# Kernel optimization log

Hardware: AMD Instinct MI355X
Metric: run time of the kernel (lower is better)

## Reference

```python
"""Hybrid bidirectional encoder layer: parallel head groups (RG-LRU | Fourier) inside a macaron SwiGLU pair.

Inputs: x (BATCH, SEQ, D_MODEL) float32 plus learned parameters (per-layer ones stacked on a leading DEPTH axis).
Output: (BATCH, SEQ, D_MODEL). Sixteen learned meta tokens are prepended (total length SEQ + N_META), pass
through every mixer as ordinary leading tokens, and are dropped from the output.
"""
import jax, jax.numpy as jnp
from jax import lax

D_MODEL = 1024
BATCH = 2
SEQ = 8192
DEPTH = 1

N_META = 16
D_MIX = D_MODEL
LRU_WIDTH = D_MIX // 2
LRU_HEADS = 8
LRU_HEAD_DIM = LRU_WIDTH // LRU_HEADS
RG_LRU_C = 8.0
CONV_WIDTH = 4
CONV_LEFT = 2
FOURIER_WIDTH = D_MIX - LRU_WIDTH
FOURIER_GROUPS = 8
FOURIER_GROUP_DIM = FOURIER_WIDTH // FOURIER_GROUPS
D_IN_PROJ = 2 * LRU_WIDTH + FOURIER_WIDTH
D_FF = 2816
EPS = 1e-6


def rms_norm(x, g):
    xf = x.astype(jnp.float32)
    y = xf * lax.rsqrt(jnp.mean(xf * xf, axis=-1, keepdims=True) + EPS)
    return (y * g.astype(jnp.float32)).astype(x.dtype)


def swiglu(h, w_in, w_out):
    gate, up = jnp.split(h @ w_in, 2, axis=-1)
    return (jax.nn.silu(gate) * up) @ w_out


def centred_depthwise_conv(x, w, b):
    T = x.shape[1]
    xp = jnp.pad(x, ((0, 0), (CONV_LEFT, CONV_WIDTH - 1 - CONV_LEFT), (0, 0)))
    out = xp[:, 0:T] * w[0]
    for k in range(1, CONV_WIDTH):
        out = out + xp[:, k:k + T] * w[k]
    return out + b


def linear_recurrence(a, b):
    def combine(l, r):
        return (l[0] * r[0], r[0] * l[1] + r[1])
    _, h = lax.associative_scan(combine, (a, b), axis=1)
    return h


def block_diag(x, w, b):
    B, T, _ = x.shape
    H, Dh, _ = w.shape
    y = jnp.einsum('bthi,hij->bthj', x.reshape(B, T, H, Dh), w)
    return y.reshape(B, T, H * Dh) + b


def rg_lru(xc, wa, ba, wx, bx, lam):
    r = jax.nn.sigmoid(block_diag(xc, wa, ba))
    i = jax.nn.sigmoid(block_diag(xc, wx, bx))
    log_a = -RG_LRU_C * r * jax.nn.softplus(-lam)
    a = jnp.exp(log_a)
    mult = jnp.sqrt(-jnp.expm1(2.0 * log_a))
    return linear_recurrence(a, mult * (i * xc))


def fourier_mix(v, w, b):
    B, T, _ = v.shape
    vg = v.astype(jnp.float32).reshape(B, T, FOURIER_GROUPS, FOURIER_GROUP_DIM)
    f = jnp.fft.fft2(vg, axes=(1, 3), norm='ortho').real
    y = jnp.einsum('btgi,gij->btgj', f, w.astype(jnp.float32))
    return y.reshape(B, T, FOURIER_WIDTH) + b.astype(jnp.float32)


def setup_inputs(seed: int = 0) -> dict:
    key = jax.random.key(seed)
    ks = jax.random.split(key, 32)
    nrm = lambda k, shape, scale: jax.random.normal(k, shape, jnp.float32) * scale
    gain = lambda k, shape: 1.0 + 0.02 * jax.random.normal(k, shape, jnp.float32)

    def lru_lambda(k):
        ac = jax.random.uniform(k, (DEPTH, LRU_WIDTH), jnp.float32, 0.9, 0.999)
        a = ac ** (1.0 / RG_LRU_C)
        return jnp.log(a) - jnp.log1p(-a)

    hd = LRU_HEAD_DIM ** -0.5
    return {
        "x": nrm(ks[0], (BATCH, SEQ, D_MODEL), 1.0),
        "meta_tokens": nrm(ks[1], (N_META, D_MODEL), 1.0),
        "norm_ffn1": gain(ks[2], (DEPTH, D_MODEL)),
        "w_ffn1_in": nrm(ks[3], (DEPTH, D_MODEL, 2 * D_FF), D_MODEL ** -0.5),
        "w_ffn1_out": nrm(ks[4], (DEPTH, D_FF, D_MODEL), D_FF ** -0.5),
        "norm_mix": gain(ks[5], (DEPTH, D_MODEL)),
        "w_in": nrm(ks[6], (DEPTH, D_MODEL, D_IN_PROJ), D_MODEL ** -0.5),
        "conv_w": nrm(ks[7], (DEPTH, CONV_WIDTH, LRU_WIDTH), CONV_WIDTH ** -0.5),
        "conv_b": nrm(ks[8], (DEPTH, LRU_WIDTH), 0.02),
        "lru_wa_fwd": nrm(ks[9], (DEPTH, LRU_HEADS, LRU_HEAD_DIM, LRU_HEAD_DIM), hd),
        "lru_ba_fwd": nrm(ks[10], (DEPTH, LRU_WIDTH), 0.02),
        "lru_wx_fwd": nrm(ks[11], (DEPTH, LRU_HEADS, LRU_HEAD_DIM, LRU_HEAD_DIM), hd),
        "lru_bx_fwd": nrm(ks[12], (DEPTH, LRU_WIDTH), 0.02),
        "lru_lambda_fwd": lru_lambda(ks[13]),
        "lru_wa_bwd": nrm(ks[14], (DEPTH, LRU_HEADS, LRU_HEAD_DIM, LRU_HEAD_DIM), hd),
        "lru_ba_bwd": nrm(ks[15], (DEPTH, LRU_WIDTH), 0.02),
        "lru_wx_bwd": nrm(ks[16], (DEPTH, LRU_HEADS, LRU_HEAD_DIM, LRU_HEAD_DIM), hd),
        "lru_bx_bwd": nrm(ks[17], (DEPTH, LRU_WIDTH), 0.02),
        "lru_lambda_bwd": lru_lambda(ks[18]),
        "fourier_w": nrm(ks[19], (DEPTH, FOURIER_GROUPS, FOURIER_GROUP_DIM, FOURIER_GROUP_DIM), FOURIER_GROUP_DIM ** -0.5),
        "fourier_b": nrm(ks[20], (DEPTH, FOURIER_WIDTH), 0.02),
        "norm_lru_out": gain(ks[21], (DEPTH, LRU_WIDTH)),
        "norm_fourier_out": gain(ks[22], (DEPTH, FOURIER_WIDTH)),
        "w_out": nrm(ks[23], (DEPTH, D_MIX, D_MODEL), D_MIX ** -0.5),
        "norm_ffn2": gain(ks[24], (DEPTH, D_MODEL)),
        "w_ffn2_in": nrm(ks[25], (DEPTH, D_MODEL, 2 * D_FF), D_MODEL ** -0.5),
        "w_ffn2_out": nrm(ks[26], (DEPTH, D_FF, D_MODEL), D_FF ** -0.5),
        "norm_final": gain(ks[27], (D_MODEL,)),
    }


def reference(x, meta_tokens, norm_ffn1, w_ffn1_in, w_ffn1_out, norm_mix, w_in, conv_w, conv_b,
              lru_wa_fwd, lru_ba_fwd, lru_wx_fwd, lru_bx_fwd, lru_lambda_fwd,
              lru_wa_bwd, lru_ba_bwd, lru_wx_bwd, lru_bx_bwd, lru_lambda_bwd,
              fourier_w, fourier_b, norm_lru_out, norm_fourier_out, w_out,
              norm_ffn2, w_ffn2_in, w_ffn2_out, norm_final):
    B = x.shape[0]
    meta = jnp.broadcast_to(meta_tokens.astype(x.dtype)[None], (B, N_META, D_MODEL))
    h = jnp.concatenate([meta, x], axis=1)

    for l in range(DEPTH):
        h = h + 0.5 * swiglu(rms_norm(h, norm_ffn1[l]), w_ffn1_in[l], w_ffn1_out[l])

        u = rms_norm(h, norm_mix[l]) @ w_in[l]
        lru_x = u[..., :LRU_WIDTH]
        lru_gate = u[..., LRU_WIDTH:2 * LRU_WIDTH]
        four_v = u[..., 2 * LRU_WIDTH:]

        xc = centred_depthwise_conv(lru_x, conv_w[l], conv_b[l]).astype(jnp.float32)
        h_fwd = rg_lru(xc, lru_wa_fwd[l].astype(jnp.float32), lru_ba_fwd[l].astype(jnp.float32),
                       lru_wx_fwd[l].astype(jnp.float32), lru_bx_fwd[l].astype(jnp.float32),
                       lru_lambda_fwd[l].astype(jnp.float32))
        h_bwd = jnp.flip(rg_lru(jnp.flip(xc, axis=1), lru_wa_bwd[l].astype(jnp.float32),
                                lru_ba_bwd[l].astype(jnp.float32), lru_wx_bwd[l].astype(jnp.float32),
                                lru_bx_bwd[l].astype(jnp.float32), lru_lambda_bwd[l].astype(jnp.float32)), axis=1)
        y_lru = (h_fwd + h_bwd) * jax.nn.gelu(lru_gate.astype(jnp.float32))
        y_lru = rms_norm(y_lru, norm_lru_out[l]).astype(h.dtype)

        y_four = rms_norm(fourier_mix(four_v, fourier_w[l], fourier_b[l]), norm_fourier_out[l]).astype(h.dtype)

        h = h + jnp.concatenate([y_lru, y_four], axis=-1) @ w_out[l]

        h = h + 0.5 * swiglu(rms_norm(h, norm_ffn2[l]), w_ffn2_in[l], w_ffn2_out[l])

    return rms_norm(h, norm_final)[:, N_META:]
```

## Files before the change

kernel.hip:

```cpp
#include <hip/hip_runtime.h>
#include <cstdio>
#include <cstdint>
#include <cmath>
namespace pg8 {
#define PG8_LAS __attribute__((address_space(3)))
typedef unsigned short bf16_t;
typedef short bf16x8 __attribute__((ext_vector_type(8)));
typedef float f32x4 __attribute__((ext_vector_type(4)));
typedef unsigned u32x4 __attribute__((ext_vector_type(4)));
constexpr int BM = 256, BK = 64, HALF = 128, HTB = HALF * BK * 2  , STAGE_BYTES = 8 * HTB, NXCD = 8, WGM = 8;

__host__ __device__ __forceinline__ int lds_byte(int r, int c) { const int st = (r >> 4) * 2 + (c >> 5), rr = r & 15, cc = c & 31, ob = rr * 64 + cc * 2; return st * 1024 + (ob ^ (((ob >> 9) & 1) << 5)); }
__host__ __device__ __forceinline__ void stage_rc(int b, int& R, int& C) { const int st = b / 1024, sb = b % 1024, swz = sb ^ (((sb >> 9) & 1) << 5); R = (st >> 1) * 16 + swz / 64; C = (st & 1) * 32 + (swz % 64) / 2; }
__host__ __device__ __forceinline__ int perm32(int rho) { const int n = rho >> 4, i = rho & 15; return 8 * (i >> 2) + 4 * n + (i & 3); }

struct Unit { int pm, pn; };
struct Gemm { const bf16_t* A; const bf16_t* Bt; int M, N, K; };

struct StaticOrder {
    int nM, nN, nwg, G, c;
    __host__ __device__ void init(int M, int N, int G_, int c_) { nM = M / BM; nN = N / BM; nwg = nM * nN; G = G_; c = c_; }
    __host__ __device__ bool next(int i, Unit& u) const {
        const long L = (long)i * G + c; if (L >= nwg) return false;
        int wgid = (int)L; { const int q = nwg / NXCD, r = nwg % NXCD, xcd = wgid % NXCD, off = wgid / NXCD; wgid = (xcd < r ? xcd * (q + 1) : r * (q + 1) + (xcd - r) * q) + off; }
// ... 247 lines not shown

#define XB_TMO      128
#define XB_XCNT(j)  (256  + 64 * (j))
#define XB_XSUB(j)  (1280 + 64 * (j))
#define XB_XGEN(j)  (2304 + 64 * (j))
#define XB_TOP      3328
#define XB_TOPGEN   3392
#define XCD_BAR_WORDS 3456
#define XB_SPIN_CAP (1u << 18)

__device__ __forceinline__ unsigned xb_ld(unsigned* p)              { return __hip_atomic_load(p, __ATOMIC_RELAXED, __HIP_MEMORY_SCOPE_AGENT); }
__device__ __forceinline__ unsigned xb_add(unsigned* p, unsigned v) { return __hip_atomic_fetch_add(p, v, __ATOMIC_RELAXED, __HIP_MEMORY_SCOPE_AGENT); }
__device__ __forceinline__ unsigned xb_xcc_id() { return (unsigned)__builtin_amdgcn_s_getreg((3 << 11) | 20) & 0xFu; }
#define XB_SPIN(cond, bar) do { unsigned _sp = 0; while (cond) { __builtin_amdgcn_s_sleep(1); \
    if ((++_sp & 255u) == 0u) { if (xb_ld(&(bar)[XB_TMO])) break; if (_sp > XB_SPIN_CAP) { atomicAdd(&(bar)[XB_TMO], 1u); break; } } } } while (0)

struct XcdBarrier {
    unsigned* bar; unsigned x;
    volatile LAS unsigned* st;
};

__device__ __forceinline__ XcdBarrier xcd_barrier_post(unsigned* bar, volatile LAS unsigned* st) {
    XcdBarrier b; b.bar = bar; b.x = xb_xcc_id(); b.st = st;
    if (threadIdx.x == 0) (void)xb_add(&bar[XB_XCNT(b.x)], 1u);
    return b;
}
__device__ __forceinline__ void xcd_barrier_complete(unsigned* bar, unsigned x, unsigned& nloc, unsigned& nx) {
    const unsigned G = gridDim.x * gridDim.y * gridDim.z;
    unsigned sum, cnt, mine, sp = 0u;
    for (;;) {
        sum = 0u; cnt = 0u; mine = 0u;
#pragma unroll
        for (unsigned j = 0; j < 16; ++j) { const unsigned c = xb_ld(&bar[XB_XCNT(j)]); sum += c; cnt += (c > 0u) ? 1u : 0u; mine = (j == x) ? c : mine; }
        if (sum == G) break;
        __builtin_amdgcn_s_sleep(1);
        if ((++sp & 255u) == 0u) { if (xb_ld(&bar[XB_TMO])) break; if (sp > XB_SPIN_CAP) { atomicAdd(&bar[XB_TMO], 1u); break; } }
    }
    nloc = mine > 0u ? mine : 1u; nx = cnt > 0u ? cnt : 1u;
}

__device__ __forceinline__ void xcd_barrier(const XcdBarrier& b) {
    asm volatile("s_waitcnt vmcnt(0)" ::: "memory");
    __syncthreads();
    if (threadIdx.x == 0) {
        unsigned* bar = b.bar;
        __builtin_amdgcn_s_waitcnt(0);
        unsigned nloc = b.st[0], nx = b.st[1];
        if (nloc == 0u) { xcd_barrier_complete(bar, b.x, nloc, nx); b.st[0] = nloc; b.st[1] = nx; }
        const unsigned old = xb_add(&bar[XB_XSUB(b.x)], 1u);
        const unsigned gen = old / nloc;
        if (old + 1u == (gen + 1u) * nloc) {
            __builtin_amdgcn_fence(__ATOMIC_RELEASE, "agent");
            asm volatile("s_waitcnt vmcnt(0)" ::: "memory");
            const unsigned og = xb_add(&bar[XB_TOP], 1u);
            const unsigned tg = og / nx;
            if (og + 1u == (tg + 1u) * nx) xb_add(&bar[XB_TOPGEN], 1u);
            else XB_SPIN(xb_ld(&bar[XB_TOPGEN]) == tg, bar);
            __builtin_amdgcn_fence(__ATOMIC_ACQUIRE, "agent");
            xb_add(&bar[XB_XGEN(b.x)], 1u);
            asm volatile("s_waitcnt vmcnt(0)" ::: "memory");
        } else {
            XB_SPIN(xb_ld(&bar[XB_XGEN(b.x)]) == gen, bar);
            __builtin_amdgcn_fence(__ATOMIC_ACQUIRE, "agent");
            asm volatile("s_waitcnt vmcnt(0)" ::: "memory");
        }
    }
    __syncthreads();
}
struct Frame {
    LAS unsigned char* lds;
    volatile LAS unsigned* MISC;
    gu32* ctl;
    int tid, lane, wave;
    int vcu, G, bx;
    const float* x; const float* meta; float* out;
    const float *g1, *w1a, *w1b, *gmix, *win, *convw, *convb, *waf, *baf, *wxf, *bxf, *lamf, *wab, *bab, *wxb, *bxb, *lamb, *fw, *fb, *glru, *gfour, *wout, *g2, *w2a, *w2b, *gfin;
    bf16 *W1A, *W1B, *WIN, *WOUT, *W2A, *W2B;
    bf16 *XN, *HB, *H1B, *U, *YB, *H2B, *XNM, *HBM, *UM;
    float *H1ACC, *SL1, *SL2, *SL3;
    bf16 *A1, *A2, *WF2, *Y, *GB, *WG; float *TW, *SUM, *CAR;
};

__device__ __forceinline__ void p0_transpose_item(const float* W, int ldw, int srcc0, int K, bf16* WT, int dstr0, int k0, const float* ksc, LAS float* scr, int lane) {
#pragma unroll 8
    for (int i = 0; i < 32; ++i) { const int kk = 2 * i + (lane >> 5); float v = W[(size_t)(k0 + kk) * ldw + srcc0 + (lane & 31)]; if (ksc) v *= ksc[k0 + kk]; scr[kk * 33 + (lane & 31)] = v; }
    LDS_WAIT(); asm volatile("" ::: "memory");
    const int c = lane & 7;
#pragma unroll
    for (int j = 0; j < 4; ++j) { const int n = (lane >> 3) + 8 * j; const LAS float* s = scr + (8 * c) * 33 + n;
        v4u o; o.x = pk2(s[0 * 33], s[1 * 33]); o.y = pk2(s[2 * 33], s[3 * 33]); o.z = pk2(s[4 * 33], s[5 * 33]); o.w = pk2(s[6 * 33], s[7 * 33]);
        *(GAS v4u*)(WT + (size_t)(dstr0 + n) * K + k0 + 8 * c) = o; }
    LDS_WAIT(); asm volatile("" ::: "memory");
}
__device__ __forceinline__ void p0_zfold_item(const float* Win, const float* gmix, bf16* WT, int k0, int g, LAS float* scr, int lane) {
    LAS float* tab = scr + 32 * 65;
    tab[lane] = cospif((float)lane * (1.0f / 32.0f));
#pragma unroll 8
    for (int i = 0; i < 32; ++i) scr[i * 65 + lane] = Win[(size_t)(k0 + i) * NIN + 1024 + 64 * g + lane];
    LDS_WAIT(); asm volatile("" ::: "memory");
    const int k = lane & 31, half = lane >> 5;
    float xv[64];
#pragma unroll
    for (int c = 0; c < 64; ++c) xv[c] = scr[k * 65 + c];
    const float gk = gmix[k0 + k];
    for (int j = 0; j < 32; ++j) {
        float acc = 0.f;
#pragma unroll
        for (int c = 0; c < 64; ++c) {
            float w;
            if (half == 0) w = tab[(j * c) & 63];
            else if (j == 0) w = (c & 1) ? -1.0f : 1.0f;
            else w = -tab[(j * c - 16) & 63];
            acc += xv[c] * w;
        }
        WT[(size_t)(1024 + 256 * half + 32 * g + j) * D + k0 + k] = (bf16)f2bf(acc * gk);
    }
    LDS_WAIT(); asm volatile("" ::: "memory");
}
__device__ __forceinline__ void rms_row_to_bf16(const float* xrow, bf16* orow, int lane) {
    const GAS f32x4* xr = (const GAS f32x4*)xrow + lane;
    f32x4 v[4]; float s = 0.f;
#pragma unroll
    for (int j = 0; j < 4; ++j) { v[j] = xr[64 * j]; s += (v[j].x * v[j].x + v[j].y * v[j].y) + (v[j].z * v[j].z + v[j].w * v[j].w); }
    const float rstd = 1.f / sqrtf(wave_sum(s) * (1.f / D) + EPS);
    GAS unsigned long long* o8 = (GAS unsigned long long*)orow + lane;
#pragma unroll
    for (int j = 0; j < 4; ++j) o8[64 * j] = (unsigned long long)pk2(v[j].x * rstd, v[j].y * rstd) | ((unsigned long long)pk2(v[j].z * rstd, v[j].w * rstd) << 32);
}
__device__ __forceinline__ int w1a_srccol(int n0) { const int pn = n0 >> 8, r = n0 & 255; return r < 128 ? 128 * pn + r : FF + 128 * pn + (r - 128); }
__device__ __forceinline__ void p0_prologue(Frame& F) {
    LAS float* scr = (LAS float*)(F.lds + RING_OFF + F.wave * 16384);
    const int gw = F.vcu * NWAVES + F.wave, NGW = F.G * NWAVES;
    constexpr int I_A = (D / 64) * (2 * FF / 32), I_B = (FF / 64) * (D / 32), I_IN = (D / 64) * (1024 / 32), I_Z = (D / 32) * 8, I_O = (D / 64) * (D / 32);
    constexpr int NITEMS = 2 * I_A + 2 * I_B + I_IN + I_Z + I_O;
    for (int it = gw; it < NITEMS; it += NGW) {
        int r = it;
        if (r < I_Z) { p0_zfold_item(F.win, F.gmix, F.WIN, 32 * (r >> 3), r & 7, scr, F.lane); continue; } r -= I_Z;
        if (r < I_A) { const int nb = r % (2 * FF / 32), kb = r / (2 * FF / 32); p0_transpose_item(F.w1a, 2 * FF, w1a_srccol(32 * nb), D, F.W1A, 32 * nb, 64 * kb, F.g1, scr, F.lane); continue; } r -= I_A;
        if (r < I_A) { const int nb = r % (2 * FF / 32), kb = r / (2 * FF / 32); p0_transpose_item(F.w2a, 2 * FF, w1a_srccol(32 * nb), D, F.W2A, 32 * nb, 64 * kb, F.g2, scr, F.lane); continue; } r -= I_A;
        if (r < I_B) { const int nb = r % (D / 32), kb = r / (D / 32); p0_transpose_item(F.w1b, D, 32 * nb, FF, F.W1B, 32 * nb, 64 * kb, nullptr, scr, F.lane); continue; } r -= I_B;
        if (r < I_B) { const int nb = r % (D / 32), kb = r / (D / 32); p0_transpose_item(F.w2b, D, 32 * nb, FF, F.W2B, 32 * nb, 64 * kb, nullptr, scr, F.lane); continue; } r -= I_B;
        if (r < I_IN) { const int nb = r % (1024 / 32), kb = r / (1024 / 32); p0_transpose_item(F.win, NIN, 32 * nb, D, F.WIN, 32 * nb, 64 * kb, F.gmix, scr, F.lane); continue; } r -= I_IN;
        { const int nb = r % (D / 32), kb = r / (D / 32); const int k0 = 64 * kb; p0_transpose_item(F.wout, D, 32 * nb, D, F.WOUT, 32 * nb, k0, k0 < LW ? F.glru : F.gfour - LW, scr, F.lane); }
    }
    for (int m = gw; m < M + NMETA; m += NGW) { if (m < M) rms_row_to_bf16(F.x + (size_t)m * D, F.XN + (size_t)m * D, F.lane); else rms_row_to_bf16(F.meta + (size_t)(m - M) * D, F.XNM + (size_t)(m - M) * D, F.lane); }
    for (int i = gw * 64 + F.lane; i < NMETA * D; i += NGW * 64) F.H1ACC[i] = 0.f;
}

typedef float f32x4m __attribute__((ext_vector_type(4)));
__device__ __forceinline__ bf16x8 ld_frag(const bf16* p) { return *(const bf16x8*)p; }
__device__ __forceinline__ void meta_stage1(Frame& F, int ct) {
    const int fr = F.lane & 15, fq = F.lane >> 4, pn = ct >> 3, within = (ct & 7) * 16;
    const bf16* a = F.XNM + fr * D + 8 * fq; const bf16* bg = F.W1A + (size_t)(256 * pn + within + fr) * D + 8 * fq; const bf16* bu = bg + (size_t)128 * D;
    f32x4 ag = {0.f, 0.f, 0.f, 0.f}, au = {0.f, 0.f, 0.f, 0.f};
#pragma unroll 8
    for (int s = 0; s < D / 32; ++s) { const bf16x8 av = ld_frag(a + 32 * s); ag = __builtin_amdgcn_mfma_f32_16x16x32_bf16(av, ld_frag(bg + 32 * s), ag, 0, 0, 0); au = __builtin_amdgcn_mfma_f32_16x16x32_bf16(av, ld_frag(bu + 32 * s), au, 0, 0, 0); }
#pragma unroll
    for (int r = 0; r < 4; ++r) F.HBM[(4 * fq + r) * FF + 16 * ct + fr] = (bf16)f2bf(pg8::silu_mul(ag[r], au[r]));
}
__device__ __forceinline__ void meta_stage2(Frame& F, int piece) {
    const int fr = F.lane & 15, fq = F.lane >> 4, ct = piece & 63, ks = piece >> 6;
    const bf16* a = F.HBM + fr * FF + 128 * ks + 8 * fq; const bf16* b = F.W1B + (size_t)(16 * ct + fr) * FF + 128 * ks + 8 * fq;
    f32x4 acc = {0.f, 0.f, 0.f, 0.f};
#pragma unroll
    for (int s = 0; s < 4; ++s) acc = __builtin_amdgcn_mfma_f32_16x16x32_bf16(ld_frag(a + 32 * s), ld_frag(b + 32 * s), acc, 0, 0, 0);
#pragma unroll
    for (int r = 0; r < 4; ++r) atomicAdd(F.H1ACC + (4 * fq + r) * D + 16 * ct + fr, acc[r]);
}
__device__ __forceinline__ void meta_stage3(Frame& F, int ct) {
    const int fr = F.lane & 15, fq = F.lane >> 4;
    const float* pm = F.meta + fr * D + 8 * fq; const float* pa = F.H1ACC + fr * D + 8 * fq; const bf16* b = F.WIN + (size_t)(16 * ct + fr) * D + 8 * fq;
    float ss = 0.f;
    for (int s = 0; s < D / 32; ++s) {
#pragma unroll
        for (int j = 0; j < 8; ++j) { const float v = pm[32 * s + j] + 0.5f * __hip_atomic_load(pa + 32 * s + j, RLX_AGENT); ss += v * v; } }
    ss += __shfl_xor(ss, 16); ss += __shfl_xor(ss, 32);
    const float rstd = 1.f / sqrtf(ss * (1.f / D) + EPS);
    f32x4 acc = {0.f, 0.f, 0.f, 0.f};
    for (int s = 0; s < D / 32; ++s) { float v[8];
#pragma unroll
        for (int j = 0; j < 8; ++j) v[j] = (pm[32 * s + j] + 0.5f * __hip_atomic_load(pa + 32 * s + j, RLX_AGENT)) * rstd;
        v4u w; w.x = pk2(v[0], v[1]); w.y = pk2(v[2], v[3]); w.z = pk2(v[4], v[5]); w.w = pk2(v[6], v[7]);
        acc = __builtin_amdgcn_mfma_f32_16x16x32_bf16(__builtin_bit_cast(bf16x8, w), ld_frag(b + 32 * s), acc, 0, 0, 0); }
#pragma unroll
    for (int r = 0; r < 4; ++r) F.UM[(4 * fq + r) * NIN + 16 * ct + fr] = (bf16)f2bf(acc[r]);
}


typedef short s16x4 __attribute__((ext_vector_type(4)));
typedef short v4i16_t __attribute__((ext_vector_type(4)));
__device__ __forceinline__ s16x4 lds_tr(LAS unsigned char* p) { return __builtin_bit_cast(s16x4, __builtin_amdgcn_ds_read_tr16_b64_v4i16((LAS v4i16_t*)p)); }
__device__ __forceinline__ bf16x8 cat8(s16x4 a, s16x4 b) { bf16x8 r; r[0] = a[0]; r[1] = a[1]; r[2] = a[2]; r[3] = a[3]; r[4] = b[0]; r[5] = b[1]; r[6] = b[2]; r[7] = b[3]; return r; }
__device__ __forceinline__ void p0_tables(Frame& F) {
    const int gid = (F.vcu * NWAVES + F.wave) * 64 + F.lane, NT = F.G * NWAVES * 64;
    for (int i = gid; i < 288 * 288; i += NT) { const int mrow = i / 288, kk = i % 288, p = mrow >= 144, k1 = mrow - 144 * p, pp = kk >= 144, t1 = kk - 144 * pp, idx = (k1 * t1) % 144;
        const float c = cospif((float)idx * (1.0f / 72.0f)), s = sinpif((float)idx * (1.0f / 72.0f)); F.A1[i] = (bf16)f2bf(p == pp ? c : (p == 0 ? s : -s)); }
    for (int i = gid; i < 57 * 144; i += NT) { const int t2 = i / 144, k1 = i % 144; const float a = (2.0f * (float)(k1 * t2)) / (float)T; F.TW[2 * i] = cospif(a); F.TW[2 * i + 1] = sinpif(a); }
    for (int i = gid; i < 128 * 128; i += NT) { const int mrow = i >> 7, kk = i & 127, p = mrow >> 6, k2 = mrow & 63, pp = kk >> 6, t2 = kk & 63; float v = 0.f;
        if (k2 < 57 && t2 < 57) { const int idx = (k2 * t2) % 57; const float c = cospif((2.0f * (float)idx) / 57.0f), s = sinpif((2.0f * (float)idx) / 57.0f); v = p == pp ? c : (p == 0 ? s : -s); }
        F.A2[i] = (bf16)f2bf(v); }
    const float sc = 1.0f / sqrtf(64.0f * (float)T);
    for (int i = gid; i < 8 * 64 * 128; i += NT) { const int g = i >> 13, n = (i >> 7) & 63, kk = i & 127, seg = kk >> 5, m = kk & 31; const float* wf = F.fw + (size_t)g * 4096 + n; float v;
        if (seg == 0) v = m == 0 ? 0.5f * wf[0] : wf[m * 64];
        else if (seg == 2) v = m == 0 ? 0.5f * wf[0] : wf[(64 - m) * 64];
        else v = m == 0 ? 0.5f * wf[32 * 64] : 0.f;
        F.WF2[i] = (bf16)f2bf(v * sc); }
}
constexpr int P1 = 528, P2 = 1040;
__device__ __forceinline__ void fft1_item(Frame& F, int it) {
    const int hc = it & 1, t2 = (it >> 1) % 57, b = (it >> 1) / 57;
    LAS unsigned char* tile = F.lds + RING_OFF;
    for (int c = F.tid; c < 144 * 32; c += NWAVES * 64) { const int t1 = c >> 5, p = (c >> 4) & 1, cc = c & 15, t = 57 * t1 + t2;
        const bf16* src = (t < NMETA ? F.UM + t * NIN : F.U + (size_t)(b * SEQ + t - NMETA) * NIN) + 1024 + 256 * p + 128 * hc + 8 * cc;
        *(LAS v4u*)(tile + t1 * P1 + p * 256 + cc * 16) = *(const v4u*)src; }
    __syncthreads();
    const int w = F.wave, lane = F.lane, g = lane >> 4, fr = lane & 15, q = fr >> 2, p4 = lane & 3;
    bf16x8 Bf[9];
#pragma unroll
    for (int ks = 0; ks < 9; ++ks) { s16x4 h[2];
#pragma unroll
        for (int t = 0; t < 2; ++t) { const int kk0 = 32 * ks + 8 * g + 4 * t, pl = kk0 >= 144 ? 1 : 0, t1 = kk0 - 144 * pl + q; h[t] = lds_tr(tile + t1 * P1 + pl * 256 + (16 * w + 4 * p4) * 2); }
        Bf[ks] = cat8(h[0], h[1]); }
    __syncthreads();
    f32x4 acc[18];
#pragma unroll
    for (int mt = 0; mt < 18; ++mt) { acc[mt] = (f32x4){0.f, 0.f, 0.f, 0.f}; const bf16* ap = F.A1 + (16 * mt + fr) * 288 + 8 * g;
#pragma unroll
        for (int ks = 0; ks < 9; ++ks) acc[mt] = __builtin_amdgcn_mfma_f32_16x16x32_bf16(*(const bf16x8*)(ap + 32 * ks), Bf[ks], acc[mt], 0, 0, 0);
        if (mt & 1) asm volatile("" ::: "memory"); }
#pragma unroll
    for (int mt = 0; mt < 9; ++mt) { const int k1 = 16 * mt + 4 * g; const f32x4* twp = (const f32x4*)(F.TW + 2 * (t2 * 144 + k1)); const f32x4 ta = twp[0], tb = twp[1];
        const float cs[8] = {ta[0], ta[1], ta[2], ta[3], tb[0], tb[1], tb[2], tb[3]};
#pragma unroll
        for (int r = 0; r < 4; ++r) { const float c = cs[2 * r], s = cs[2 * r + 1], yr = acc[mt][r], yi = acc[mt + 9][r];
            LAS unsigned char* o = tile + (k1 + r) * P1 + (16 * w + fr) * 2;
            *(LAS bf16*)o = (bf16)f2bf(yr * c + yi * s); *(LAS bf16*)(o + 256) = (bf16)f2bf(yi * c - yr * s); } }
    __syncthreads();
    for (int c = F.tid; c < 144 * 32; c += NWAVES * 64) { const int k1 = c >> 5, p = (c >> 4) & 1, cc = c & 15;
        *(v4u*)(F.Y + ((size_t)(b * 144 + k1) * 57 + t2) * 512 + 256 * p + 128 * hc + 8 * cc) = *(LAS v4u*)(tile + k1 * P1 + p * 256 + cc * 16); }
    __syncthreads();
}
__device__ __forceinline__ void fft2_item(Frame& F, int it) {
    const int b = it / 144, k1 = it % 144;
    LAS unsigned char* tile = F.lds + RING_OFF;
    const bf16* ysrc = F.Y + (size_t)(b * 144 + k1) * 57 * 512;
    for (int c = F.tid; c < 64 * 64; c += NWAVES * 64) { const int t2 = c >> 6, cc = c & 63; v4u v = {0u, 0u, 0u, 0u}; if (t2 < 57) v = *(const v4u*)(ysrc + t2 * 512 + 8 * cc); *(LAS v4u*)(tile + t2 * P2 + cc * 16) = v; }
    __syncthreads();
    const int w = F.wave, lane = F.lane, g = lane >> 4, fr = lane & 15, q = fr >> 2, p4 = lane & 3;
    bf16x8 Bf[2][4];
#pragma unroll
    for (int nt = 0; nt < 2; ++nt)
#pragma unroll
        for (int ks = 0; ks < 4; ++ks) { s16x4 h[2];
#pragma unroll
            for (int t = 0; t < 2; ++t) { const int kk0 = 32 * ks + 8 * g + 4 * t, pl = kk0 >> 6, t2 = (kk0 & 63) + q; h[t] = lds_tr(tile + t2 * P2 + pl * 512 + (32 * w + 16 * nt + 4 * p4) * 2); }
            Bf[nt][ks] = cat8(h[0], h[1]); }
    __syncthreads();
    f32x4 acc[8][2];
#pragma unroll
    for (int mt = 0; mt < 8; ++mt) { acc[mt][0] = (f32x4){0.f, 0.f, 0.f, 0.f}; acc[mt][1] = (f32x4){0.f, 0.f, 0.f, 0.f}; const bf16* ap = F.A2 + (16 * mt + fr) * 128 + 8 * g;
#pragma unroll
        for (int ks = 0; ks < 4; ++ks) { const bf16x8 a = *(const bf16x8*)(ap + 32 * ks);
            acc[mt][0] = __builtin_amdgcn_mfma_f32_16x16x32_bf16(a, Bf[0][ks], acc[mt][0], 0, 0, 0); acc[mt][1] = __builtin_amdgcn_mfma_f32_16x16x32_bf16(a, Bf[1][ks], acc[mt][1], 0, 0, 0); }
        if (mt & 1) asm volatile("" ::: "memory"); }
#pragma unroll
    for (int mt = 0; mt < 8; ++mt) { const int p = mt >> 2, k2b = 16 * (mt & 3) + 4 * g;
#pragma unroll
        for (int r = 0; r < 4; ++r) if (k2b + r < 57) {
#pragma unroll
            for (int nt = 0; nt < 2; ++nt) *(LAS bf16*)(tile + (k2b + r) * P2 + p * 512 + (32 * w + 16 * nt + fr) * 2) = (bf16)f2bf(acc[mt][nt][r]); } }
    __syncthreads();
    for (int c = F.tid; c < 57 * 64; c += NWAVES * 64) { const int k2 = c >> 6, cc = c & 63; *(v4u*)(F.GB + ((size_t)b * T + k1 + 144 * k2) * 512 + 8 * cc) = *(LAS v4u*)(tile + k2 * P2 + cc * 16); }
    __syncthreads();
}
__device__ __forceinline__ void ffin_item(Frame& F, int it) {
    const int b = it >> 7, j0 = 64 * (it & 127);
    LAS unsigned char* tile = F.lds + RING_OFF; LAS float* part = (LAS float*)(F.lds + RING_OFF + 68 * 1024); LAS float* rs = part + 512;
    const int w = F.wave, lane = F.lane, fq = lane >> 4, fr = lane & 15;
    bf16x8 Bf[4][4];
#pragma unroll
    for (int nt = 0; nt < 4; ++nt)
#pragma unroll
        for (int ks = 0; ks < 4; ++ks) Bf[nt][ks] = *(const bf16x8*)(F.WF2 + (size_t)((w * 64 + 16 * nt + fr) * 128 + 32 * ks + 8 * fq));
    f32x4 acc[4][4];
#pragma unroll
    for (int mt = 0; mt < 4; ++mt) { const int k = NMETA + j0 + 16 * mt + fr, kp = T - k; const bf16* gk = F.GB + ((size_t)b * T + k) * 512 + 32 * w + 8 * fq; const bf16* gm = F.GB + ((size_t)b * T + kp) * 512 + 32 * w + 8 * fq;
        const bf16x8 a0 = *(const bf16x8*)gk, a1 = *(const bf16x8*)(gk + 256), a2 = *(const bf16x8*)gm, a3 = *(const bf16x8*)(gm + 256);
#pragma unroll
        for (int nt = 0; nt < 4; ++nt) { f32x4 c = {0.f, 0.f, 0.f, 0.f};
            c = __builtin_amdgcn_mfma_f32_16x16x32_bf16(a0, Bf[nt][0], c, 0, 0, 0); c = __builtin_amdgcn_mfma_f32_16x16x32_bf16(a1, Bf[nt][1], c, 0, 0, 0);
            c = __builtin_amdgcn_mfma_f32_16x16x32_bf16(a2, Bf[nt][2], c, 0, 0, 0); c = __builtin_amdgcn_mfma_f32_16x16x32_bf16(a3, Bf[nt][3], c, 0, 0, 0); acc[mt][nt] = c; }
        asm volatile("" ::: "memory"); }
    float bv[4];
#pragma unroll
    for (int nt = 0; nt < 4; ++nt) bv[nt] = F.fb[64 * w + 16 * nt + fr];
#pragma unroll
    for (int mt = 0; mt < 4; ++mt)
#pragma unroll
        for (int r = 0; r < 4; ++r) { float ss = 0.f;
#pragma unroll
            for (int nt = 0; nt < 4; ++nt) { acc[mt][nt][r] += bv[nt]; ss += acc[mt][nt][r] * acc[mt][nt][r]; }
            ss += __shfl_xor(ss, 1); ss += __shfl_xor(ss, 2); ss += __shfl_xor(ss, 4); ss += __shfl_xor(ss, 8);
            if (fr == 0) part[w * 64 + 16 * mt + 4 * fq + r] = ss; }
    __syncthreads();
    if (F.tid < 64) { float s = 0.f;
#pragma unroll
        for (int ww = 0; ww < 8; ++ww) s += part[ww * 64 + F.tid];
        rs[F.tid] = 1.0f / sqrtf(s * (1.0f / LW) + EPS); }
    __syncthreads();
#pragma unroll
    for (int mt = 0; mt < 4; ++mt)
#pragma unroll
        for (int r = 0; r < 4; ++r) { const int row = 16 * mt + 4 * fq + r; const float rr = rs[row];
#pragma unroll
            for (int nt = 0; nt < 4; ++nt) *(LAS bf16*)(tile + row * P2 + (64 * w + 16 * nt + fr) * 2) = (bf16)f2bf(acc[mt][nt][r] * rr); }
    __syncthreads();
    for (int c = F.tid; c < 64 * 64; c += NWAVES * 64) { const int row = c >> 6, cc = c & 63; *(v4u*)(F.YB + (size_t)(b * SEQ + j0 + row) * D + 512 + 8 * cc) = *(LAS v4u*)(tile + row * P2 + cc * 16); }
    __syncthreads();
}


__device__ __forceinline__ float lru_x_at(const bf16* U, const bf16* UM, int b, int t, int C) {
    if (t < 0 || t >= T) return 0.f;
    return bf2f(t < NMETA ? UM[t * NIN + C] : U[(size_t)(b * SEQ + t - NMETA) * NIN + C]);
}
constexpr int NCH = 257, SCAN_WAVE_BYTES = 17408, SCAN_PART_OFF = 8 * SCAN_WAVE_BYTES;
__device__ __forceinline__ float sigmoid_fast(float x) { return __builtin_amdgcn_rcpf(1.0f + __builtin_amdgcn_exp2f(x * -1.44269504089f)); }
__device__ __forceinline__ float em1_poly(float x) { return x * (1.0f + x * (0.5f + x * ((1.0f / 6.0f) + x * ((1.0f / 24.0f) + x * ((1.0f / 120.0f) + x * (1.0f / 720.0f)))))); }
__device__ __forceinline__ void p0_gate_weights(Frame& F) {
    const int gid = (F.vcu * NWAVES + F.wave) * 64 + F.lane, NT = F.G * NWAVES * 64;
    const float* w00 = F.waf; const float* w01 = F.wxf; const float* w10 = F.wab; const float* w11 = F.wxb;
    for (int i = gid; i < 8 * 64 * 64; i += NT) { const int k = i & 63, n = (i >> 6) & 63, h = i >> 12; const int s = (h * 64 + k) * 64 + n, d = h * 16384 + n * 64 + k;
        F.WG[d] = (bf16)f2bf(w00[s]); F.WG[d + 4096] = (bf16)f2bf(w01[s]); F.WG[d + 8192] = (bf16)f2bf(w10[s]); F.WG[d + 12288] = (bf16)f2bf(w11[s]); }
}
template <int PASS, int DIR, int MT> __device__ __forceinline__ void scan_mt(Frame& F, int b, int t0, int C, int lane, int fr, int fq, LAS float* xcf, LAS float* pre, const bf16x8 (&Bf)[2][4][2],
                                                                          float ba, float bx, float c8, float (&hy)[32], float& hst, float& pp) {
    bf16x8 a[2];
#pragma unroll
    for (int ks = 0; ks < 2; ++ks) { const LAS f32x4* p = (const LAS f32x4*)(xcf + (16 * MT + fr) * 68 + 32 * ks + 8 * fq); const f32x4 u = p[0], v = p[1];
        v4u w; w.x = pg8::cvt_pk_bf16(u[0], u[1]); w.y = pg8::cvt_pk_bf16(u[2], u[3]); w.z = pg8::cvt_pk_bf16(v[0], v[1]); w.w = pg8::cvt_pk_bf16(v[2], v[3]); a[ks] = __builtin_bit_cast(bf16x8, w); }
#pragma unroll
    for (int wh = 0; wh < 2; ++wh)
#pragma unroll
        for (int nt = 0; nt < 4; ++nt) { f32x4 acc = {0.f, 0.f, 0.f, 0.f};
            acc = __builtin_amdgcn_mfma_f32_16x16x32_bf16(a[0], Bf[wh][nt][0], acc, 0, 0, 0); acc = __builtin_amdgcn_mfma_f32_16x16x32_bf16(a[1], Bf[wh][nt][1], acc, 0, 0, 0);
#pragma unroll
            for (int r = 0; r < 4; ++r) pre[(wh * 16 + 4 * fq + r) * 68 + 16 * nt + fr] = acc[r]; }
    LDS_WAIT(); asm volatile("" ::: "memory");
    float gt[16];
    if (PASS == 2 && DIR == 1) {
#pragma unroll
        for (int i = 0; i < 16; ++i) gt[i] = bf2f(F.U[(size_t)(b * SEQ + t0 - NMETA + 16 * MT + i) * NIN + 512 + C]); }
#pragma unroll
    for (int ii = 0; ii < 16; ++ii) { const int i = DIR ? 15 - ii : ii; const int row = 16 * MT + i;
        const float rp = pre[i * 68 + lane] + ba, ip = pre[(16 + i) * 68 + lane] + bx, xcr = xcf[row * 68 + lane];
        const float r = sigmoid_fast(rp), ig = sigmoid_fast(ip), la = c8 * r, la2 = la + la;
        const float av = __builtin_amdgcn_exp2f(la * 1.44269504089f);
        const float m2 = la2 > -0.3f ? -em1_poly(la2) : 1.0f - av * av;
        hst = av * hst + __builtin_amdgcn_sqrtf(m2) * (ig * xcr); pp *= av;
        if (PASS == 2) { if (DIR == 0) hy[row] = hst; else { const float g = gt[i]; const float z = 1.5957691216057308f * (g + 0.044715f * g * g * g); hy[row] = (hy[row] + hst) * g * sigmoid_fast(z); } }
        if ((ii & 3) == 3) asm volatile("" ::: "memory"); }
    LDS_WAIT(); asm volatile("" ::: "memory");
}
template <int PASS, int DIR> __device__ __forceinline__ void scan_dir(Frame& F, int b, int c, int t0, bool ismeta, int h, int C, int lane, int fr, int fq, LAS float* xcf, LAS float* pre, float (&hy)[32]) {
    const float* lamp = DIR ? F.lamb : F.lamf; const float ba = (DIR ? F.bab : F.baf)[C], bx = (DIR ? F.bxb : F.bxf)[C];
    const float c8 = -8.0f * log1pf(expf(-lamp[C]));
    bf16x8 Bf[2][4][2];
#pragma unroll
    for (int wh = 0; wh < 2; ++wh)
#pragma unroll
        for (int nt = 0; nt < 4; ++nt)
#pragma unroll
            for (int ks = 0; ks < 2; ++ks) Bf[wh][nt][ks] = *(const bf16x8*)(F.WG + (size_t)((((h * 2 + DIR) * 2 + wh) * 64 + 16 * nt + fr) * 64 + 32 * ks + 8 * fq));
    float hst = 0.f, pp = 1.0f;
    if (PASS == 2) hst = F.CAR[(size_t)((b * 2 + DIR) * NCH + c) * LW + C];
    if (DIR == 0) { scan_mt<PASS, 0, 0>(F, b, t0, C, lane, fr, fq, xcf, pre, Bf, ba, bx, c8, hy, hst, pp); if (!ismeta) scan_mt<PASS, 0, 1>(F, b, t0, C, lane, fr, fq, xcf, pre, Bf, ba, bx, c8, hy, hst, pp); }
    else          { if (!ismeta) scan_mt<PASS, 1, 1>(F, b, t0, C, lane, fr, fq, xcf, pre, Bf, ba, bx, c8, hy, hst, pp); scan_mt<PASS, 1, 0>(F, b, t0, C, lane, fr, fq, xcf, pre, Bf, ba, bx, c8, hy, hst, pp); }
    if (PASS == 1) { typedef float f32x2v __attribute__((ext_vector_type(2))); *(f32x2v*)(F.SUM + ((size_t)((b * 2 + DIR) * NCH + c) * LW + C) * 2) = (f32x2v){pp, hst}; }
}
template <int PASS> __device__ __forceinline__ void scan_item(Frame& F, int b, int c) {
    int opq = 0; asm volatile("" : "+v"(opq));
    const int h = F.wave, lane = F.lane + opq, C = 64 * h + lane, fr = lane & 15, fq = lane >> 4;
    LAS float* xcf = (LAS float*)(F.lds + RING_OFF + h * SCAN_WAVE_BYTES);
    LAS float* pre = xcf + 32 * 68;
    const bool ismeta = (c == 0); const int t0 = ismeta ? 0 : NMETA + 32 * (c - 1);
    { float x[35];
#pragma unroll
      for (int i = 0; i < 35; ++i) x[i] = lru_x_at(F.U, F.UM, b, t0 - 2 + i, C);
      const float cw0 = F.convw[C], cw1 = F.convw[LW + C], cw2 = F.convw[2 * LW + C], cw3 = F.convw[3 * LW + C], cb = F.convb[C];
#pragma unroll
      for (int r = 0; r < 32; ++r) xcf[r * 68 + lane] = cb + cw0 * x[r] + cw1 * x[r + 1] + cw2 * x[r + 2] + cw3 * x[r + 3]; }
    LDS_WAIT(); asm volatile("" ::: "memory");
    float hy[32];
    scan_dir<PASS, 0>(F, b, c, t0, ismeta, h, C, lane, fr, fq, xcf, pre, hy);
    asm volatile("" ::: "memory");
    if (PASS == 2 || !ismeta) scan_dir<PASS, 1>(F, b, c, t0, ismeta, h, C, lane, fr, fq, xcf, pre, hy);
    if (PASS == 2) {
        LAS float* sq = pre;
        LAS float* part = (LAS float*)(F.lds + RING_OFF + SCAN_PART_OFF); LAS float* rs = part + 256;
#pragma unroll
        for (int r = 0; r < 32; ++r) sq[r * 65 + lane] = hy[r] * hy[r];
        LDS_WAIT(); asm volatile("" ::: "memory");
        { const int rr = lane & 31, hh = lane >> 5; float s = 0.f;
#pragma unroll
          for (int j = 0; j < 32; ++j) s += sq[rr * 65 + 32 * hh + j];
          s += __shfl_xor(s, 32); if (lane < 32) part[h * 32 + lane] = s; }
        __syncthreads();
// ... 155 lines not shown
```

Baseline: 1.289 ms.

## Batch global loads into registers before LDS stores across prologue and FFT stages

Result: faster. 1.124 ms (-12.8%).

```diff
diff --git a/kernel.hip b/kernel.hip
--- a/kernel.hip
+++ b/kernel.hip
@@ -353,13 +353,18 @@
 };
 
 __device__ __forceinline__ void p0_transpose_item(const float* W, int ldw, int srcc0, int K, bf16* WT, int dstr0, int k0, const float* ksc, LAS float* scr, int lane) {
-#pragma unroll 8
-    for (int i = 0; i < 32; ++i) { const int kk = 2 * i + (lane >> 5); float v = W[(size_t)(k0 + kk) * ldw + srcc0 + (lane & 31)]; if (ksc) v *= ksc[k0 + kk]; scr[kk * 33 + (lane & 31)] = v; }
+    float v[32];
+#pragma unroll
+    for (int i = 0; i < 32; ++i) v[i] = W[(size_t)(k0 + 2 * i + (lane >> 5)) * ldw + srcc0 + (lane & 31)];
+    const int c = lane & 7;
+    f32x4 s0 = {1.f, 1.f, 1.f, 1.f}, s1 = {1.f, 1.f, 1.f, 1.f};
+    if (ksc) { s0 = *(const f32x4*)(ksc + k0 + 8 * c); s1 = *(const f32x4*)(ksc + k0 + 8 * c + 4); }
+#pragma unroll
+    for (int i = 0; i < 32; ++i) scr[(2 * i + (lane >> 5)) * 33 + (lane & 31)] = v[i];
     LDS_WAIT(); asm volatile("" ::: "memory");
-    const int c = lane & 7;
 #pragma unroll
     for (int j = 0; j < 4; ++j) { const int n = (lane >> 3) + 8 * j; const LAS float* s = scr + (8 * c) * 33 + n;
-        v4u o; o.x = pk2(s[0 * 33], s[1 * 33]); o.y = pk2(s[2 * 33], s[3 * 33]); o.z = pk2(s[4 * 33], s[5 * 33]); o.w = pk2(s[6 * 33], s[7 * 33]);
+        v4u o; o.x = pk2(s[0 * 33] * s0[0], s[1 * 33] * s0[1]); o.y = pk2(s[2 * 33] * s0[2], s[3 * 33] * s0[3]); o.z = pk2(s[4 * 33] * s1[0], s[5 * 33] * s1[1]); o.w = pk2(s[6 * 33] * s1[2], s[7 * 33] * s1[3]);
         *(GAS v4u*)(WT + (size_t)(dstr0 + n) * K + k0 + 8 * c) = o; }
     LDS_WAIT(); asm volatile("" ::: "memory");
 }
@@ -375,16 +380,11 @@
     for (int c = 0; c < 64; ++c) xv[c] = scr[k * 65 + c];
     const float gk = gmix[k0 + k];
     for (int j = 0; j < 32; ++j) {
+        const int jm = (half && j == 0) ? 32 : j, sh = (half && j > 0) ? 16 : 0; const float sg = (half && j > 0) ? -1.0f : 1.0f;
         float acc = 0.f;
 #pragma unroll
-        for (int c = 0; c < 64; ++c) {
-            float w;
-            if (half == 0) w = tab[(j * c) & 63];
-            else if (j == 0) w = (c & 1) ? -1.0f : 1.0f;
-            else w = -tab[(j * c - 16) & 63];
-            acc += xv[c] * w;
-        }
-        WT[(size_t)(1024 + 256 * half + 32 * g + j) * D + k0 + k] = (bf16)f2bf(acc * gk);
+        for (int c = 0; c < 64; ++c) acc += xv[c] * tab[(jm * c - sh) & 63];
+        WT[(size_t)(1024 + 256 * half + 32 * g + j) * D + k0 + k] = (bf16)f2bf(acc * sg * gk);
     }
     LDS_WAIT(); asm volatile("" ::: "memory");
 }
@@ -397,16 +397,30 @@
     GAS unsigned long long* o8 = (GAS unsigned long long*)orow + lane;
 #pragma unroll
     for (int j = 0; j < 4; ++j) o8[64 * j] = (unsigned long long)pk2(v[j].x * rstd, v[j].y * rstd) | ((unsigned long long)pk2(v[j].z * rstd, v[j].w * rstd) << 32);
+}
+__device__ __forceinline__ void rms_row2_to_bf16(const float* xa, bf16* oa, const float* xb, bf16* ob, int lane) {
+    const GAS f32x4* pa = (const GAS f32x4*)xa + lane; const GAS f32x4* pb = (const GAS f32x4*)xb + lane;
+    f32x4 va[4], vb[4]; float sa = 0.f, sb = 0.f;
+#pragma unroll
+    for (int j = 0; j < 4; ++j) { va[j] = pa[64 * j]; vb[j] = pb[64 * j]; }
+#pragma unroll
+    for (int j = 0; j < 4; ++j) { sa += (va[j].x * va[j].x + va[j].y * va[j].y) + (va[j].z * va[j].z + va[j].w * va[j].w); sb += (vb[j].x * vb[j].x + vb[j].y * vb[j].y) + (vb[j].z * vb[j].z + vb[j].w * vb[j].w); }
+    const float ra = 1.f / sqrtf(wave_sum(sa) * (1.f / D) + EPS), rb = 1.f / sqrtf(wave_sum(sb) * (1.f / D) + EPS);
+    GAS unsigned long long* qa = (GAS unsigned long long*)oa + lane; GAS unsigned long long* qb = (GAS unsigned long long*)ob + lane;
+#pragma unroll
+    for (int j = 0; j < 4; ++j) { qa[64 * j] = (unsigned long long)pk2(va[j].x * ra, va[j].y * ra) | ((unsigned long long)pk2(va[j].z * ra, va[j].w * ra) << 32);
+        qb[64 * j] = (unsigned long long)pk2(vb[j].x * rb, vb[j].y * rb) | ((unsigned long long)pk2(vb[j].z * rb, vb[j].w * rb) << 32); }
 }
 __device__ __forceinline__ int w1a_srccol(int n0) { const int pn = n0 >> 8, r = n0 & 255; return r < 128 ? 128 * pn + r : FF + 128 * pn + (r - 128); }
 __device__ __forceinline__ void p0_prologue(Frame& F) {
     LAS float* scr = (LAS float*)(F.lds + RING_OFF + F.wave * 16384);
     const int gw = F.vcu * NWAVES + F.wave, NGW = F.G * NWAVES;
     constexpr int I_A = (D / 64) * (2 * FF / 32), I_B = (FF / 64) * (D / 32), I_IN = (D / 64) * (1024 / 32), I_Z = (D / 32) * 8, I_O = (D / 64) * (D / 32);
-    constexpr int NITEMS = 2 * I_A + 2 * I_B + I_IN + I_Z + I_O;
+    constexpr int NITEMS = 2 * I_A + 2 * I_B + I_IN + I_O;
+    static_assert(I_Z == 256, "one Fourier-fold item per workgroup");
+    if (F.wave == 0) for (int z = F.vcu; z < I_Z; z += F.G) p0_zfold_item(F.win, F.gmix, F.WIN, 32 * (z >> 3), z & 7, scr, F.lane);
     for (int it = gw; it < NITEMS; it += NGW) {
         int r = it;
-        if (r < I_Z) { p0_zfold_item(F.win, F.gmix, F.WIN, 32 * (r >> 3), r & 7, scr, F.lane); continue; } r -= I_Z;
         if (r < I_A) { const int nb = r % (2 * FF / 32), kb = r / (2 * FF / 32); p0_transpose_item(F.w1a, 2 * FF, w1a_srccol(32 * nb), D, F.W1A, 32 * nb, 64 * kb, F.g1, scr, F.lane); continue; } r -= I_A;
         if (r < I_A) { const int nb = r % (2 * FF / 32), kb = r / (2 * FF / 32); p0_transpose_item(F.w2a, 2 * FF, w1a_srccol(32 * nb), D, F.W2A, 32 * nb, 64 * kb, F.g2, scr, F.lane); continue; } r -= I_A;
         if (r < I_B) { const int nb = r % (D / 32), kb = r / (D / 32); p0_transpose_item(F.w1b, D, 32 * nb, FF, F.W1B, 32 * nb, 64 * kb, nullptr, scr, F.lane); continue; } r -= I_B;
@@ -414,7 +428,8 @@
         if (r < I_IN) { const int nb = r % (1024 / 32), kb = r / (1024 / 32); p0_transpose_item(F.win, NIN, 32 * nb, D, F.WIN, 32 * nb, 64 * kb, F.gmix, scr, F.lane); continue; } r -= I_IN;
         { const int nb = r % (D / 32), kb = r / (D / 32); const int k0 = 64 * kb; p0_transpose_item(F.wout, D, 32 * nb, D, F.WOUT, 32 * nb, k0, k0 < LW ? F.glru : F.gfour - LW, scr, F.lane); }
     }
-    for (int m = gw; m < M + NMETA; m += NGW) { if (m < M) rms_row_to_bf16(F.x + (size_t)m * D, F.XN + (size_t)m * D, F.lane); else rms_row_to_bf16(F.meta + (size_t)(m - M) * D, F.XNM + (size_t)(m - M) * D, F.lane); }
+    for (int m = gw; m < M; m += 2 * NGW) { const int m2 = m + NGW; rms_row2_to_bf16(F.x + (size_t)m * D, F.XN + (size_t)m * D, F.x + (size_t)m2 * D, F.XN + (size_t)m2 * D, F.lane); }
+    if (gw < NMETA) rms_row_to_bf16(F.meta + (size_t)gw * D, F.XNM + (size_t)gw * D, F.lane);
     for (int i = gw * 64 + F.lane; i < NMETA * D; i += NGW * 64) F.H1ACC[i] = 0.f;
 }
 
@@ -481,9 +496,12 @@
 __device__ __forceinline__ void fft1_item(Frame& F, int it) {
     const int hc = it & 1, t2 = (it >> 1) % 57, b = (it >> 1) / 57;
     LAS unsigned char* tile = F.lds + RING_OFF;
-    for (int c = F.tid; c < 144 * 32; c += NWAVES * 64) { const int t1 = c >> 5, p = (c >> 4) & 1, cc = c & 15, t = 57 * t1 + t2;
-        const bf16* src = (t < NMETA ? F.UM + t * NIN : F.U + (size_t)(b * SEQ + t - NMETA) * NIN) + 1024 + 256 * p + 128 * hc + 8 * cc;
-        *(LAS v4u*)(tile + t1 * P1 + p * 256 + cc * 16) = *(const v4u*)src; }
+    { v4u tmp[9];
+#pragma unroll
+      for (int i = 0; i < 9; ++i) { const int c = F.tid + 512 * i, t1 = c >> 5, p = (c >> 4) & 1, cc = c & 15, t = 57 * t1 + t2;
+        const bf16* src = (t < NMETA ? F.UM + t * NIN : F.U + (size_t)(b * SEQ + t - NMETA) * NIN) + 1024 + 256 * p + 128 * hc + 8 * cc; tmp[i] = *(const v4u*)src; }
+#pragma unroll
+      for (int i = 0; i < 9; ++i) { const int c = F.tid + 512 * i, t1 = c >> 5, p = (c >> 4) & 1, cc = c & 15; *(LAS v4u*)(tile + t1 * P1 + p * 256 + cc * 16) = tmp[i]; } }
     __syncthreads();
     const int w = F.wave, lane = F.lane, g = lane >> 4, fr = lane & 15, q = fr >> 2, p4 = lane & 3;
     bf16x8 Bf[9];
@@ -507,7 +525,8 @@
             LAS unsigned char* o = tile + (k1 + r) * P1 + (16 * w + fr) * 2;
             *(LAS bf16*)o = (bf16)f2bf(yr * c + yi * s); *(LAS bf16*)(o + 256) = (bf16)f2bf(yi * c - yr * s); } }
     __syncthreads();
-    for (int c = F.tid; c < 144 * 32; c += NWAVES * 64) { const int k1 = c >> 5, p = (c >> 4) & 1, cc = c & 15;
+#pragma unroll
+    for (int i = 0; i < 9; ++i) { const int c = F.tid + 512 * i, k1 = c >> 5, p = (c >> 4) & 1, cc = c & 15;
         *(v4u*)(F.Y + ((size_t)(b * 144 + k1) * 57 + t2) * 512 + 256 * p + 128 * hc + 8 * cc) = *(LAS v4u*)(tile + k1 * P1 + p * 256 + cc * 16); }
     __syncthreads();
 }
@@ -515,7 +534,11 @@
     const int b = it / 144, k1 = it % 144;
     LAS unsigned char* tile = F.lds + RING_OFF;
     const bf16* ysrc = F.Y + (size_t)(b * 144 + k1) * 57 * 512;
-    for (int c = F.tid; c < 64 * 64; c += NWAVES * 64) { const int t2 = c >> 6, cc = c & 63; v4u v = {0u, 0u, 0u, 0u}; if (t2 < 57) v = *(const v4u*)(ysrc + t2 * 512 + 8 * cc); *(LAS v4u*)(tile + t2 * P2 + cc * 16) = v; }
+    { v4u tmp[8];
+#pragma unroll
+      for (int i = 0; i < 8; ++i) { const int c = F.tid + 512 * i, t2 = c >> 6, cc = c & 63; tmp[i] = *(const v4u*)(ysrc + (t2 < 57 ? t2 : 56) * 512 + 8 * cc); if (t2 >= 57) tmp[i] = (v4u){0u, 0u, 0u, 0u}; }
+#pragma unroll
+      for (int i = 0; i < 8; ++i) { const int c = F.tid + 512 * i, t2 = c >> 6, cc = c & 63; *(LAS v4u*)(tile + t2 * P2 + cc * 16) = tmp[i]; } }
     __syncthreads();
     const int w = F.wave, lane = F.lane, g = lane >> 4, fr = lane & 15, q = fr >> 2, p4 = lane & 3;
     bf16x8 Bf[2][4];
@@ -541,7 +564,8 @@
 #pragma unroll
             for (int nt = 0; nt < 2; ++nt) *(LAS bf16*)(tile + (k2b + r) * P2 + p * 512 + (32 * w + 16 * nt + fr) * 2) = (bf16)f2bf(acc[mt][nt][r]); } }
     __syncthreads();
-    for (int c = F.tid; c < 57 * 64; c += NWAVES * 64) { const int k2 = c >> 6, cc = c & 63; *(v4u*)(F.GB + ((size_t)b * T + k1 + 144 * k2) * 512 + 8 * cc) = *(LAS v4u*)(tile + k2 * P2 + cc * 16); }
+#pragma unroll
+    for (int i = 0; i < 8; ++i) { const int c = F.tid + 512 * i, k2 = c >> 6, cc = c & 63; if (k2 < 57) *(v4u*)(F.GB + ((size_t)b * T + k1 + 144 * k2) * 512 + 8 * cc) = *(LAS v4u*)(tile + k2 * P2 + cc * 16); }
     __syncthreads();
 }
 __device__ __forceinline__ void ffin_item(Frame& F, int it) {
@@ -586,14 +610,17 @@
 #pragma unroll
             for (int nt = 0; nt < 4; ++nt) *(LAS bf16*)(tile + row * P2 + (64 * w + 16 * nt + fr) * 2) = (bf16)f2bf(acc[mt][nt][r] * rr); }
     __syncthreads();
-    for (int c = F.tid; c < 64 * 64; c += NWAVES * 64) { const int row = c >> 6, cc = c & 63; *(v4u*)(F.YB + (size_t)(b * SEQ + j0 + row) * D + 512 + 8 * cc) = *(LAS v4u*)(tile + row * P2 + cc * 16); }
+#pragma unroll
+    for (int i = 0; i < 8; ++i) { const int c = F.tid + 512 * i, row = c >> 6, cc = c & 63; *(v4u*)(F.YB + (size_t)(b * SEQ + j0 + row) * D + 512 + 8 * cc) = *(LAS v4u*)(tile + row * P2 + cc * 16); }
     __syncthreads();
 }
 
 
 __device__ __forceinline__ float lru_x_at(const bf16* U, const bf16* UM, int b, int t, int C) {
-    if (t < 0 || t >= T) return 0.f;
-    return bf2f(t < NMETA ? UM[t * NIN + C] : U[(size_t)(b * SEQ + t - NMETA) * NIN + C]);
+    const int tc = t < 0 ? 0 : (t >= T ? T - 1 : t);
+    const bf16* p = tc < NMETA ? UM + tc * NIN + C : U + (size_t)(b * SEQ + tc - NMETA) * NIN + C;
+    const float v = bf2f(*p);
+    return (t < 0 || t >= T) ? 0.f : v;
 }
 constexpr int NCH = 257, SCAN_WAVE_BYTES = 17408, SCAN_PART_OFF = 8 * SCAN_WAVE_BYTES;
 __device__ __forceinline__ float sigmoid_fast(float x) { return __builtin_amdgcn_rcpf(1.0f + __builtin_amdgcn_exp2f(x * -1.44269504089f)); }
```
